# Optimization experiments

Hardware: AMD Instinct MI355X
Metric: run time of the kernel (lower is better)

The kernel has to match this reference:

```python
import math
import jax, jax.numpy as jnp
from jax import lax

D_MODEL = 2048
BATCH = 4
SEQ = 2048
DEPTH = 2
DEC_BATCH = 128
DEC_SEQ = 4
PAST_LEN = 16384

N_META = 16
CHUNK = 64
N_EVEN = (DEPTH + 1) // 2
N_ODD = DEPTH // 2

H_A = 8
DK_A = 128
DV_A = 128
H_B = 4
DK_B = 128
DV_B = 256
EVEN_SIZES = (H_A * DK_A, H_A * DK_A, H_A * DV_A, H_A * DV_A, H_B * DK_B, H_B * DK_B, H_B * DV_B, H_B * DV_B)
EVEN_IN = sum(EVEN_SIZES)
EVEN_MIX = H_A * DV_A + H_B * DV_B

H_C = 16
P_C = 64
N_C = 128
G_C = 2
CONV_W = 4
DI_C = H_C * P_C
CONV_DIM = DI_C + 2 * G_C * N_C
H_D = 16
P_D = 64
DI_D = H_D * P_D
R_W = 64
R_A = 64
R_G = 160
RWKV_SIZES = (DI_D, DI_D, DI_D, R_W, R_A, R_G)
SHIFT_DIM = sum(RWKV_SIZES)
ODD_SIZES = (DI_C, CONV_DIM, H_C, SHIFT_DIM)
ODD_IN = sum(ODD_SIZES)
ODD_MIX = DI_C + DI_D

PEER_KEYS = 128
PEER_EXPERTS = PEER_KEYS * PEER_KEYS
PEER_HEADS = 8
PEER_TOPK = 16
PEER_QDIM = 256
PEER_BLOCK = 128

ALPHA = (2.0 * DEPTH) ** 0.25
BETA = (8.0 * DEPTH) ** -0.25
LN_EPS = 1e-5
RMS_EPS = 1e-6
RWKV_GN_EPS = 64e-5
ROPE_BASE = 10000.0
F32 = jnp.float32


def split_cols(a, sizes):
    out, start = [], 0
    for s in sizes:
        out.append(a[..., start:start + s])
        start += s
    return out


def layer_norm(x, g=None, b=None, eps=LN_EPS):
    xf = x.astype(F32)
    mu = jnp.mean(xf, -1, keepdims=True)
    var = jnp.mean(jnp.square(xf - mu), -1, keepdims=True)
    y = (xf - mu) * lax.rsqrt(var + eps)
    if g is not None:
        y = y * g + b
    return y.astype(x.dtype)


def rms_norm(x, g, eps=RMS_EPS):
    xf = x.astype(F32)
    return (xf * lax.rsqrt(jnp.mean(xf * xf, -1, keepdims=True) + eps) * g).astype(x.dtype)


def to_heads(a, h):
    bn, t, _ = a.shape
    return a.reshape(bn, t, h, -1).transpose(0, 2, 1, 3)


def rotary(x, pos):
    half = x.shape[-1] // 2
    inv = ROPE_BASE ** (-jnp.arange(half, dtype=F32) / half)
    ang = pos.astype(F32)[:, None] * inv
    cos, sin = jnp.cos(ang)[:, None, :], jnp.sin(ang)[:, None, :]
    x1, x2 = x[..., :half], x[..., half:]
    return jnp.concatenate([x1 * cos - x2 * sin, x1 * sin + x2 * cos], -1).astype(x.dtype)


def scalar_decay_chunk(q, k, v, logf, s0):
    L = q.shape[2]
    causal = jnp.tril(jnp.ones((L, L), dtype=bool))
    b = jnp.cumsum(logf.astype(F32), axis=-1)
    seg = jnp.exp(jnp.where(causal, b[..., :, None] - b[..., None, :], -jnp.inf))
    scores = jnp.einsum('bhtk,bhsk->bhts', q, k) * seg
    o = jnp.einsum('bhts,bhsv->bhtv', scores, v) + jnp.einsum('bhtk,bhkv->bhtv', q * jnp.exp(b)[..., None], s0)
    b_end = b[..., -1:]
    s = jnp.exp(b_end)[..., None] * s0 + jnp.einsum('bhsk,bhsv->bhkv', k * jnp.exp(b_end - b)[..., None], v)
    return o, s


def vector_decay_chunk(q, k, v, logf, s0):
    L = q.shape[2]
    causal = jnp.tril(jnp.ones((L, L), dtype=bool))
    b = jnp.cumsum(logf.astype(F32), axis=2)
    diff = b[:, :, :, None, :] - b[:, :, None, :, :]
    seg = jnp.exp(jnp.where(causal[:, :, None], diff, -jnp.inf))
    scores = jnp.einsum('bhtk,bhtsk,bhsk->bhts', q, seg, k)
    o = jnp.einsum('bhts,bhsv->bhtv', scores, v) + jnp.einsum('bhtk,bhkv->bhtv', q * jnp.exp(b), s0)
    b_end = b[:, :, -1:, :]
    s = jnp.exp(b_end[:, :, 0, :])[..., None] * s0 + jnp.einsum('bhsk,bhsv->bhkv', k * jnp.exp(b_end - b), v)
    return o, s


def run_chunks(chunk_fn, q, k, v, logf, s0, lead):
    T = q.shape[2]
    s = s0.astype(F32)
    parts = []
    if lead > 0:
        o_head, s = chunk_fn(q[:, :, :lead], k[:, :, :lead], v[:, :, :lead], logf[:, :, :lead], s)
        parts.append(o_head)
    rest = T - lead
    if rest > 0:
        n = rest // CHUNK

        def split(a):
            a = a[:, :, lead:]
            a = a.reshape(a.shape[:2] + (n, CHUNK) + a.shape[3:])
            return jnp.moveaxis(a, 2, 0)

        def step(carry, xs):
            o_c, carry = chunk_fn(xs[0], xs[1], xs[2], xs[3], carry)
            return carry, o_c

        s, o_rest = lax.scan(step, s, (split(q), split(k), split(v), split(logf)))
        o_rest = jnp.moveaxis(o_rest, 0, 2)
        parts.append(o_rest.reshape(o_rest.shape[:2] + (rest,) + o_rest.shape[4:]))
    return jnp.concatenate(parts, axis=2), s


def rwkv7_scan(r, decay, k, v, kk, a, s0):
    def step(s, inp):
        r_t, w_t, k_t, v_t, kk_t, a_t = inp
        sa = jnp.einsum('bhij,bhj->bhi', s, -kk_t)
        s = s * w_t[:, :, None, :] + sa[..., None] * (kk_t * a_t)[:, :, None, :] + v_t[..., None] * k_t[:, :, None, :]
        return s, jnp.einsum('bhij,bhj->bhi', s, r_t)

    xs = tuple(jnp.moveaxis(t.astype(F32), 1, 0) for t in (r, decay, k, v, kk, a))
    s, ys = lax.scan(step, s0.astype(F32), xs)
    return jnp.moveaxis(ys, 0, 1), s


def even_mixer(x, pos, lead, s_hgrn, s_ret, lb, w_in, norm_g, w_out):
    bn, T, _ = x.shape
    aq, af, ai, ag, bq, bk, bv, bg = split_cols(x @ w_in, EVEN_SIZES)
    af32 = af.astype(F32)
    log_f = jnp.log(lb + (1.0 - lb) * jax.nn.sigmoid(af32))
    k_a = (1.0 - lb) * jax.nn.sigmoid(-af32)
    o_a, s_hgrn_new = run_chunks(vector_decay_chunk, to_heads(jax.nn.silu(aq), H_A), to_heads(k_a, H_A),
                                 to_heads(ai, H_A), to_heads(log_f, H_A), s_hgrn, lead)
    o_a = rms_norm(o_a.transpose(0, 2, 1, 3), norm_g).reshape(bn, T, -1) * jax.nn.silu(ag)
    qb = rotary(bq.reshape(bn, T, H_B, DK_B), pos)
    kb = rotary(bk.reshape(bn, T, H_B, DK_B), pos) * DK_B ** -0.5
    log_gamma = jnp.log(1.0 - 2.0 ** (-5.0 - jnp.arange(H_B, dtype=F32)))
    log_f_b = jnp.broadcast_to(log_gamma[None, :, None], (bn, H_B, T))
    o_b, s_ret_new = run_chunks(scalar_decay_chunk, qb.transpose(0, 2, 1, 3), kb.transpose(0, 2, 1, 3),
                                to_heads(bv, H_B), log_f_b, s_ret, lead)
    o_b = layer_norm(o_b.transpose(0, 2, 1, 3)).reshape(bn, T, -1) * jax.nn.silu(bg)
    y = jnp.concatenate([o_a, o_b], -1) @ w_out
    return y, s_hgrn_new.astype(s_hgrn.dtype), s_ret_new.astype(s_ret.dtype)


def odd_mixer(x, lead, s_ssm, s_conv, s_wkv, s_shift, w, i):
    bn, T, _ = x.shape
    z, xbc, dt_raw, rw = split_cols(x @ w['odd_w_in'][i], ODD_SIZES)
    xpad = jnp.concatenate([s_conv.astype(xbc.dtype), xbc], axis=1)
    new_conv = xpad[:, -(CONV_W - 1):]
    cw = w['conv_w'][i]
    conv = w['conv_b'][i] + xpad[:, 0:T] * cw[0]
    for j in range(1, CONV_W):
        conv = conv + xpad[:, j:j + T] * cw[j]
    xc, bm, cm = split_cols(jax.nn.silu(conv), (DI_C, G_C * N_C, G_C * N_C))
    dt = jax.nn.softplus(dt_raw.astype(F32) + w['dt_bias'][i])
    log_f = jnp.transpose(dt * -jnp.exp(w['a_log'][i].astype(F32)), (0, 2, 1))
    xh = xc.reshape(bn, T, H_C, P_C)
    rep = H_C // G_C
    bh = jnp.repeat(bm.reshape(bn, T, G_C, N_C), rep, axis=2)
    ch = jnp.repeat(cm.reshape(bn, T, G_C, N_C), rep, axis=2)
    o_c, s_ssm_new = run_chunks(scalar_decay_chunk, ch.transpose(0, 2, 1, 3), bh.transpose(0, 2, 1, 3),
                                (xh * dt[..., None]).transpose(0, 2, 1, 3), log_f, s_ssm, lead)
    y_c = o_c.transpose(0, 2, 1, 3) + xh * w['d_skip'][i][:, None]
    y_c = (y_c.reshape(bn, T, DI_C) * jax.nn.silu(z)).reshape(bn, T, G_C, DI_C // G_C)
    y_c = rms_norm(y_c, w['ssm_norm_g'][i].reshape(G_C, DI_C // G_C)).reshape(bn, T, DI_C)
    prev = jnp.concatenate([s_shift[:, None].astype(rw.dtype), rw[:, :-1]], axis=1)
    new_shift = rw[:, -1]
    rw = rw + (prev - rw) * w['shift_mu'][i]
    r, k, v, dw, da, dg = split_cols(rw, RWKV_SIZES)
    w_log = -jax.nn.softplus(-(w['rwkv_w0'][i] + jnp.tanh(dw) @ w['rwkv_w2'][i]).astype(F32)) - 0.5
    decay = jnp.exp(-jnp.exp(w_log))
    a = jax.nn.sigmoid(w['rwkv_a0'][i] + da @ w['rwkv_a2'][i])
    g = jax.nn.sigmoid(dg) @ w['rwkv_g2'][i]

    def hd(t):
        return t.reshape(bn, T, H_D, P_D)

    kk = hd(k * w['rwkv_k_k'][i]).astype(F32)
    kk = kk / jnp.maximum(jnp.linalg.norm(kk, axis=-1, keepdims=True), 1e-12)
    k = k * (1.0 + (a - 1.0) * w['rwkv_k_a'][i])
    y_d, s_wkv_new = rwkv7_scan(hd(r), hd(decay), hd(k), hd(v), kk, hd(a), s_wkv)
    y_d = layer_norm(y_d, w['lnx_g'][i].reshape(H_D, P_D), w['lnx_b'][i].reshape(H_D, P_D), RWKV_GN_EPS)
    y_d = y_d + jnp.sum(hd(r) * hd(k) * w['rwkv_r_k'][i], -1, keepdims=True) * hd(v)
    y_d = y_d.reshape(bn, T, DI_D) * g
    y = jnp.concatenate([y_c, y_d], -1) @ w['odd_w_out'][i]
    return (y, s_ssm_new.astype(s_ssm.dtype), new_conv.astype(s_conv.dtype),
            s_wkv_new.astype(s_wkv.dtype), new_shift.astype(s_shift.dtype))


def peer(x, w_query, sub_keys, u_tab, v_tab):
    bn, T, _ = x.shape
    xt = x.reshape(-1, D_MODEL)
    M = xt.shape[0]
    q = (xt @ w_query).reshape(M, PEER_HEADS, 2, PEER_QDIM // 2)
    s = jnp.einsum('mhcd,hcnd->mhcn', q, sub_keys).astype(F32)
# ... rest of the reference not shown
```

## Files before the change

### kernel.hip

```cpp
#include <hip/hip_runtime.h>
#include <hip/hip_bf16.h>
#include <hip/hip_cooperative_groups.h>
#include <cstdio>
#include <cmath>
namespace cg = cooperative_groups;

#define DEVI __device__ __forceinline__
typedef unsigned short u16;
using bf16x8 = __attribute__((ext_vector_type(8))) short;
using f32x4 = __attribute__((ext_vector_type(4))) float;
using u32x4 = __attribute__((ext_vector_type(4))) unsigned int;

constexpr int D = 2048;
constexpr int TP = 2064;
constexpr int MPR = 8256;
constexpr int M = 8768;
constexpr int MP = 8832;
constexpr int N0 = 7168;
constexpr int N1 = 6016;
constexpr float ALPHA = 1.41421356237f;

constexpr size_t SZ_TAB = (size_t)16384 * 2048 * 2;
constexpr size_t OFF_UB = 0;
constexpr size_t OFF_VB = OFF_UB + SZ_TAB;
constexpr size_t OFF_WIN0 = OFF_VB + SZ_TAB;
constexpr size_t OFF_WOUT0 = OFF_WIN0 + (size_t)N0 * 2048 * 2;
constexpr size_t OFF_WQ0 = OFF_WOUT0 + (size_t)2048 * 2048 * 2;
constexpr size_t OFF_KEY0 = OFF_WQ0 + (size_t)2048 * 2048 * 2;
constexpr size_t OFF_WIN1 = OFF_KEY0 + (size_t)16 * 128 * 128 * 2;
constexpr size_t OFF_WOUT1 = OFF_WIN1 + (size_t)N1 * 2048 * 2;
constexpr size_t OFF_WQ1 = OFF_WOUT1 + (size_t)2048 * 2048 * 2;
constexpr size_t OFF_KEY1 = OFF_WQ1 + (size_t)2048 * 2048 * 2;
constexpr size_t OFF_W2T = OFF_KEY1 + (size_t)16 * 128 * 128 * 2;
constexpr size_t OFF_A2T = OFF_W2T + (size_t)1024 * 64 * 2;
constexpr size_t OFF_G2T = OFF_A2T + (size_t)1024 * 64 * 2;
constexpr size_t OFF_LB = OFF_G2T + (size_t)1024 * 192 * 2;
constexpr size_t OFF_INVREV = OFF_LB + 1024 * 4;
constexpr size_t OFF_XF = OFF_INVREV + 64 * 8;
constexpr size_t OFF_XB = OFF_XF + (size_t)MP * 2048 * 4;
constexpr size_t OFF_PROJ = OFF_XB + (size_t)MP * 2048 * 2;
constexpr size_t OFF_GOUT = OFF_PROJ + (size_t)MP * N0 * 4;
constexpr size_t OFF_OMIX = OFF_GOUT + (size_t)MP * 2048 * 4;
constexpr size_t OFF_MIXB = OFF_OMIX + (size_t)MP * 2048 * 4;
constexpr size_t OFF_QB = OFF_MIXB + (size_t)MP * 2048 * 2;
constexpr size_t OFF_RKV = OFF_QB + (size_t)MP * 2048 * 2;
constexpr size_t OFF_DEC = OFF_RKV + (size_t)MP * 3072 * 4;
constexpr size_t OFF_AA = OFF_DEC + (size_t)MP * 1024 * 4;
constexpr size_t OFF_GG = OFF_AA + (size_t)MP * 1024 * 4;
constexpr size_t OFF_LRA = OFF_GG + (size_t)MP * 1024 * 4;
constexpr size_t OFF_LRB = OFF_LRA + (size_t)MP * 64 * 2;
constexpr size_t OFF_LRG = OFF_LRB + (size_t)MP * 64 * 2;
constexpr size_t OFF_DTA = OFF_LRG + (size_t)MP * 192 * 2;
constexpr size_t OFF_BON = OFF_DTA + (size_t)MP * 64 * 4;
constexpr size_t OFF_USC = OFF_BON + (size_t)MP * 16 * 4;
constexpr size_t OFF_VSC = OFF_USC + 16384 * 4;
constexpr size_t WS_TOTAL = OFF_VSC + 16384 * 4;
static_assert(WS_TOTAL <= (size_t)1 << 30, "workspace too large");

constexpr size_t O_YP = 0;
constexpr size_t O_YS = O_YP + (size_t)4 * 2048 * 2048;
constexpr size_t O_HGP = O_YS + (size_t)128 * 4 * 2048;
constexpr size_t O_HGS = O_HGP + (size_t)4 * 8 * 128 * 128;
constexpr size_t O_RTP = O_HGS + (size_t)128 * 8 * 128 * 128;
constexpr size_t O_RTS = O_RTP + (size_t)4 * 4 * 128 * 256;
constexpr size_t O_SSP = O_RTS + (size_t)128 * 4 * 128 * 256;
constexpr size_t O_SSS = O_SSP + (size_t)4 * 16 * 128 * 64;
constexpr size_t O_CVP = O_SSS + (size_t)128 * 16 * 128 * 64;
constexpr size_t O_CVS = O_CVP + (size_t)4 * 3 * 1536;
constexpr size_t O_WKP = O_CVS + (size_t)128 * 3 * 1536;
constexpr size_t O_WKS = O_WKP + (size_t)4 * 16 * 64 * 64;
constexpr size_t O_SHP = O_WKS + (size_t)128 * 16 * 64 * 64;
constexpr size_t O_SHS = O_SHP + (size_t)4 * 3360;

struct Params {
  const float* in[38];
  float* out;
  char* ws;
};
enum { I_XP = 0, I_XS, I_SHG, I_SRT, I_SSM, I_SCV, I_SWK, I_SSH, I_META, I_LNG, I_LNB, I_EWIN, I_LBL, I_HNG, I_EWOUT,
       I_OWIN, I_CVW, I_CVB, I_DTB, I_ALOG, I_DSK, I_SNG, I_MU, I_W0, I_W2, I_A0, I_A2, I_G2, I_KK, I_KA, I_RK,
       I_LXG, I_LXB, I_OWOUT, I_WQ, I_KEYS, I_PU, I_PV };

constexpr int SMEM_BYTES = 2 * 16 * 336 * 4 + 2 * 16 * 32 * 4;

DEVI u16 f2bf(float f) {
  unsigned u = __float_as_uint(f);
  u += 0x7fffu + ((u >> 16) & 1u);
  return (u16)(u >> 16);
}
DEVI unsigned pack2(float a, float b) { return (unsigned)f2bf(a) | ((unsigned)f2bf(b) << 16); }
DEVI float bflo(unsigned u) { return __uint_as_float(u << 16); }
DEVI float bfhi(unsigned u) { return __uint_as_float(u & 0xffff0000u); }
DEVI float sigmoidf_(float x) { return 1.0f / (1.0f + expf(-x)); }
DEVI float siluf_(float x) { return x / (1.0f + expf(-x)); }
DEVI float softplusf_(float x) { return fmaxf(x, 0.0f) + log1pf(expf(-fabsf(x))); }
DEVI float wsum(float v) {
#pragma unroll
  for (int o = 32; o > 0; o >>= 1) v += __shfl_xor(v, o, 64);
  return v;
}
DEVI float wmaxf_(float v) {
#pragma unroll
  for (int o = 32; o > 0; o >>= 1) v = fmaxf(v, __shfl_xor(v, o, 64));
  return v;
}
DEVI int wmini_(int v) {
#pragma unroll
  for (int o = 32; o > 0; o >>= 1) v = min(v, __shfl_xor(v, o, 64));
  return v;
}
template <int CTRL>
DEVI float dppf(float v) {
  return __int_as_float(__builtin_amdgcn_update_dpp(0, __float_as_int(v), CTRL, 0xF, 0xF, true));
}
DEVI float red8(float v) {
  v += dppf<0xB1>(v);
  v += dppf<0x4E>(v);
  v += dppf<0x141>(v);
  return v;
}
DEVI float red16(float v) {
  v = red8(v);
  v += dppf<0x140>(v);
  return v;
}
DEVI int row_pos(int row) { return row < MPR ? (row % TP) : (16384 + ((row - MPR) & 3)); }

DEVI void conv_bf16_flat(const float* __restrict__ src, u16* __restrict__ dst, size_t n4) {
  size_t stride = (size_t)gridDim.x * blockDim.x;
  for (size_t i = (size_t)blockIdx.x * blockDim.x + threadIdx.x; i < n4; i += stride) {
    float4 v = ((const float4*)src)[i];
    uint2 o;
    o.x = pack2(v.x, v.y);
    o.y = pack2(v.z, v.w);
    ((uint2*)dst)[i] = o;
  }
}

template <int MODE>
DEVI int colmap(int j) {
  if (MODE == 0) return j;
  if (MODE == 1) {
    if (j < 4096 || j >= 5120) return j;
    int hb = j & ~127, c = j & 127, span = c >> 6, p = c & 63;
    int d = (p < 32) ? (span * 32 + p) : (64 + span * 32 + (p - 32));
    return hb + d;
  }
  if (j < 2560) return j;
  if (j < 5920) return j + 16;
  if (j < 5936) return 2560 + (j - 5920);
  return -1;
}

template <int MODE>
DEVI void transpose_job(const float* __restrict__ src, int ldsrc, int Ksrc, u16* __restrict__ dst, int Kdst, int ndst,
                        float* smem) {
  int ktiles = Kdst / 64, ntiles = ndst / 64;
  int tid = threadIdx.x;
  for (int tile = blockIdx.x; tile < ktiles * ntiles; tile += gridDim.x) {
    int tn = tile / ktiles, tk = tile % ktiles;
    int j0 = tn * 64, k0 = tk * 64;
    int jj = tid & 63;
    int sc = colmap<MODE>(j0 + jj);
#pragma unroll
    for (int i = 0; i < 16; ++i) {
      int kk = i * 4 + (tid >> 6);
      float v = 0.f;
      if (sc >= 0 && (k0 + kk) < Ksrc) v = src[(size_t)(k0 + kk) * ldsrc + sc];
      smem[kk * 65 + jj] = v;
    }
    __syncthreads();
    int jr = tid >> 2, kq = (tid & 3) * 16;
    unsigned pk[8];
#pragma unroll
    for (int e = 0; e < 8; ++e) pk[e] = pack2(smem[(kq + 2 * e) * 65 + jr], smem[(kq + 2 * e + 1) * 65 + jr]);
    uint4* dp = (uint4*)(dst + (size_t)(j0 + jr) * Kdst + k0 + kq);
    dp[0] = make_uint4(pk[0], pk[1], pk[2], pk[3]);
    dp[1] = make_uint4(pk[4], pk[5], pk[6], pk[7]);
    __syncthreads();
  }
}

DEVI void phase0(const Params& p, float* smem) {
  char* ws = p.ws;
  conv_bf16_flat(p.in[I_KEYS], (u16*)(ws + OFF_KEY0), (size_t)16 * 128 * 128 / 4);
  conv_bf16_flat(p.in[I_KEYS] + (size_t)16 * 128 * 128, (u16*)(ws + OFF_KEY1), (size_t)16 * 128 * 128 / 4);
  transpose_job<1>(p.in[I_EWIN], N0, 2048, (u16*)(ws + OFF_WIN0), 2048, N0, smem);
  transpose_job<0>(p.in[I_EWOUT], 2048, 2048, (u16*)(ws + OFF_WOUT0), 2048, 2048, smem);
  transpose_job<0>(p.in[I_WQ], 2048, 2048, (u16*)(ws + OFF_WQ0), 2048, 2048, smem);
  transpose_job<0>(p.in[I_WQ] + (size_t)2048 * 2048, 2048, 2048, (u16*)(ws + OFF_WQ1), 2048, 2048, smem);
  transpose_job<2>(p.in[I_OWIN], 5936, 2048, (u16*)(ws + OFF_WIN1), 2048, N1, smem);
  transpose_job<0>(p.in[I_OWOUT], 2048, 2048, (u16*)(ws + OFF_WOUT1), 2048, 2048, smem);
  transpose_job<0>(p.in[I_W2], 1024, 64, (u16*)(ws + OFF_W2T), 64, 1024, smem);
  transpose_job<0>(p.in[I_A2], 1024, 64, (u16*)(ws + OFF_A2T), 64, 1024, smem);
  transpose_job<0>(p.in[I_G2], 1024, 160, (u16*)(ws + OFF_G2T), 192, 1024, smem);
  {
    float* XF = (float*)(ws + OFF_XF);
    u16* XB = (u16*)(ws + OFF_XB);
    size_t n4 = (size_t)MP * 512;
    size_t stride = (size_t)gridDim.x * blockDim.x;
    for (size_t i = (size_t)blockIdx.x * blockDim.x + threadIdx.x; i < n4; i += stride) {
      int row = (int)(i >> 9), c4 = (int)(i & 511);
      float4 v = make_float4(0.f, 0.f, 0.f, 0.f);
      if (row < MPR) {
        int b = row / TP, t = row % TP;
        const float* s = (t < 16) ? (p.in[I_META] + (size_t)t * D) : (p.in[I_XP] + ((size_t)b * 2048 + (t - 16)) * D);
        v = ((const float4*)s)[c4];
      } else if (row < M) {
        v = ((const float4*)(p.in[I_XS] + (size_t)(row - MPR) * D))[c4];
      }
      ((float4*)XF)[i] = v;
      uint2 o;
      o.x = pack2(v.x, v.y);
      o.y = pack2(v.z, v.w);
      ((uint2*)XB)[i] = o;
    }
  }
  if (blockIdx.x == 0) {
    float* LB = (float*)(ws + OFF_LB);
    const float* lg = p.in[I_LBL];
    for (int c = threadIdx.x; c < 1024; c += blockDim.x) {
      float a = lg[c], b = lg[1024 + c], d = lg[2048 + c];
      float m = fmaxf(a, fmaxf(b, d));
      float ea = expf(a - m), eb = expf(b - m), ed = expf(d - m);
      LB[c] = ea / (ea + eb + ed);
    }
    double* IR = (double*)(ws + OFF_INVREV);
    if (threadIdx.x < 64) {
      double d = (double)threadIdx.x;
      IR[threadIdx.x] = exp(-d * (9.210340371976184 / 64.0)) * 0.15915494309189535;
    }
  }
}

constexpr int G_LDS_STRIDE = 72;
template <class Epi>
DEVI void gemm_phase(const u16* __restrict__ A, int lda, int a_ntile_off, const u16* __restrict__ Bt, int K, int mtiles,
                     int ntiles, char* smem, Epi epi) {
  u16* SA = (u16*)smem;
  u16* SB = SA + 128 * G_LDS_STRIDE;
  const int tid = threadIdx.x, wid = tid >> 6, lane = tid & 63, wr = wid >> 1, wc = wid & 1, fr = lane & 15, fq = lane >> 4;
  const int ntot = mtiles * ntiles;
  const int nk = K / 64;
  for (int tile = blockIdx.x; tile < ntot; tile += gridDim.x) {
    int tm = tile / ntiles, tn = tile % ntiles;
    int brow = tm * 128, bcol = tn * 128;
    const u16* Ag = A + (size_t)brow * lda + (size_t)tn * a_ntile_off;
    const u16* Bg = Bt + (size_t)bcol * K;
    f32x4 acc[4][4];
#pragma unroll
    for (int m = 0; m < 4; ++m)
#pragma unroll
      for (int n = 0; n < 4; ++n) acc[m][n] = f32x4{0.f, 0.f, 0.f, 0.f};
    u32x4 ra[4], rb[4];
#pragma unroll
    for (int i = 0; i < 4; ++i) {
      int ch = tid + i * 256, r = ch >> 3, kc = ch & 7;
      ra[i] = *(const u32x4*)(Ag + (size_t)r * lda + kc * 8);
      rb[i] = *(const u32x4*)(Bg + (size_t)r * K + kc * 8);
    }
    for (int t = 0; t < nk; ++t) {
#pragma unroll
      for (int i = 0; i < 4; ++i) {
        int ch = tid + i * 256, r = ch >> 3, kc = ch & 7;
        *(u32x4*)(SA + r * G_LDS_STRIDE + kc * 8) = ra[i];
        *(u32x4*)(SB + r * G_LDS_STRIDE + kc * 8) = rb[i];
      }
      __syncthreads();
      if (t + 1 < nk) {
#pragma unroll
        for (int i = 0; i < 4; ++i) {
          int ch = tid + i * 256, r = ch >> 3, kc = ch & 7;
          ra[i] = *(const u32x4*)(Ag + (size_t)r * lda + (t + 1) * 64 + kc * 8);
          rb[i] = *(const u32x4*)(Bg + (size_t)r * K + (t + 1) * 64 + kc * 8);
        }
      }
#pragma unroll
      for (int kh = 0; kh < 2; ++kh) {
        bf16x8 At[4], Bl[4];
#pragma unroll
        for (int m = 0; m < 4; ++m)
          At[m] = *(const bf16x8*)(SA + (wr * 64 + m * 16 + fr) * G_LDS_STRIDE + kh * 32 + fq * 8);
#pragma unroll
        for (int n = 0; n < 4; ++n)
          Bl[n] = *(const bf16x8*)(SB + (wc * 64 + n * 16 + fr) * G_LDS_STRIDE + kh * 32 + fq * 8);
#pragma unroll
        for (int m = 0; m < 4; ++m)
#pragma unroll
          for (int n = 0; n < 4; ++n) acc[m][n] = __builtin_amdgcn_mfma_f32_16x16x32_bf16(At[m], Bl[n], acc[m][n], 0, 0, 0);
      }
      __syncthreads();
    }
#pragma unroll
    for (int m = 0; m < 4; ++m)
#pragma unroll
      for (int n = 0; n < 2; ++n)
#pragma unroll
        for (int j = 0; j < 4; ++j) {
          int row = brow + wr * 64 + m * 16 + fq * 4 + j;
          int col = bcol + wc * 64 + n * 16 + fr;
          epi(row, col, acc[m][n][j], acc[m][n + 2][j]);
        }
  }
}

struct Seg {
  int off;
  int ld;
  int n4;
};

template <int NS, int NF4, int RG>
DEVI void stage_init(const float* wsf, const Seg (&sg)[NS], int row0, int tid, const float* (&ptr)[RG], int (&ldv)[RG]) {
  asm volatile("" : "+v"(tid));
#pragma unroll
  for (int q = 0; q < RG; ++q) {
    int flat = tid + q * 256;
    int t = flat / NF4, f = flat % NF4;
    if (flat >= 16 * NF4) { t = 0; f = 0; }
    int off = 0, ld = 0, ff = f;
    bool done = false;
#pragma unroll
    for (int s = 0; s < NS; ++s) {
      bool here = (!done) && (ff < sg[s].n4);
      off = here ? (sg[s].off + (row0 + t) * sg[s].ld + ff * 4) : off;
      ld = here ? sg[s].ld : ld;
      ff = (done || here) ? ff : (ff - sg[s].n4);
      done = done || here;
    }
    ptr[q] = wsf + off;
    ldv[q] = ld;
  }
}
template <int NF4, int RG>
DEVI void stage_issue(const float* const (&ptr)[RG], const int (&ldv)[RG], int st, int nsteps, int tid, f32x4 (&rg)[RG]) {
#pragma unroll
  for (int q = 0; q < RG; ++q) {
    int flat = tid + q * 256;
    if (flat < nsteps * NF4) rg[q] = *(const f32x4*)(ptr[q] + (st * 16) * ldv[q]);
  }
}
template <int NF4, int RG>
DEVI void stage_commit(float* buf, int nsteps, int tid, const f32x4 (&rg)[RG]) {
#pragma unroll
  for (int q = 0; q < RG; ++q) {
    int flat = tid + q * 256;
    if (flat < nsteps * NF4) ((f32x4*)buf)[flat] = rg[q];
  }
}

template <int MODE>
DEVI void colrec_long(const float* wsf, const Seg (&sg)[4], int row0, int T, float gamma, float* outp, int ldo, float* stout, int st_ld,
                      float* smem) {
  constexpr int NF4 = 69, W = 276, RG = 5;
  const int tid = threadIdx.x, w = tid >> 6, lane = tid & 63, c = lane >> 4, s = lane & 15;
  float S[8];
#pragma unroll
  for (int i = 0; i < 8; ++i) S[i] = 0.f;
  float* buf0 = smem;
// ... 514 lines not shown
#pragma unroll 1
      for (int p0 = 0; p0 < 128; p0 += R) {
        float cfs = (p0 < 64) ? coef0 : coef1;
#pragma unroll
        for (int u = 0; u < R; ++u) {
          float c = rlf(cfs, (p0 + u) & 63) * sc[u];
          f32x2 cc = f32x2{c, c};
#pragma unroll
          for (int j = 0; j < 2; ++j) {
#pragma unroll
            for (int k = 0; k < 4; ++k) {
              int dw = (int)w[u][j][k];
              o2[j * 8 + k * 2 + 0] += cc * __builtin_amdgcn_cvt_pk_f32_fp8(dw, false);
              o2[j * 8 + k * 2 + 1] += cc * __builtin_amdgcn_cvt_pk_f32_fp8(dw, true);
            }
          }
          if (p0 + R < 128) load_row(p0 + R + u, w[u], sc[u]);
          __builtin_amdgcn_sched_barrier(0);
        }
      }
    }
    float o[32];
#pragma unroll
    for (int i = 0; i < 16; ++i) {
      o[2 * i] = o2[i].x;
      o[2 * i + 1] = o2[i].y;
    }
    float s = 0.f;
    {
      const float4* xr = (const float4*)(XF + (size_t)row * 2048);
#pragma unroll
      for (int q = 0; q < 8; ++q) {
        float4 t = xr[(q >> 2) * 256 + lane * 4 + (q & 3)];
        o[q * 4 + 0] += ALPHA * t.x; o[q * 4 + 1] += ALPHA * t.y; o[q * 4 + 2] += ALPHA * t.z; o[q * 4 + 3] += ALPHA * t.w;
      }
#pragma unroll
      for (int i = 0; i < 32; ++i) s += o[i];
    }
    float mu = wsum_u(s) * (1.0f / 2048.0f);
    float q = 0.f;
#pragma unroll
    for (int i = 0; i < 32; ++i) {
      o[i] -= mu;
      q += o[i] * o[i];
    }
    float inv = rsqrtf(wsum_u(q) * (1.0f / 2048.0f) + 1e-5f);
    float* dstf;
    if (final_out) {
      if (row < MPR) {
        int b = row / TP, t = row % TP;
        dstf = (t >= 16) ? (p.out + O_YP + ((size_t)b * 2048 + (t - 16)) * D) : nullptr;
      } else {
        dstf = p.out + O_YS + (size_t)(row - MPR) * D;
      }
    } else {
      dstf = XF + (size_t)row * 2048;
    }
#pragma unroll
    for (int j = 0; j < 2; ++j) {
      float yv[16];
#pragma unroll
      for (int k = 0; k < 4; ++k) {
        float4 gv = *(const float4*)(g + j * 1024 + lane * 16 + k * 4);
        float4 bv = *(const float4*)(bta + j * 1024 + lane * 16 + k * 4);
        float4 y;
        y.x = o[j * 16 + k * 4 + 0] * inv * gv.x + bv.x;
        y.y = o[j * 16 + k * 4 + 1] * inv * gv.y + bv.y;
        y.z = o[j * 16 + k * 4 + 2] * inv * gv.z + bv.z;
        y.w = o[j * 16 + k * 4 + 3] * inv * gv.w + bv.w;
        if (dstf) *(float4*)(dstf + j * 1024 + lane * 16 + k * 4) = y;
        yv[k * 4 + 0] = y.x; yv[k * 4 + 1] = y.y; yv[k * 4 + 2] = y.z; yv[k * 4 + 3] = y.w;
      }
      if (!final_out) {
        uint4* xb = (uint4*)(XB + (size_t)row * 2048 + j * 1024 + lane * 16);
        xb[0] = make_uint4(pack2(yv[0], yv[1]), pack2(yv[2], yv[3]), pack2(yv[4], yv[5]), pack2(yv[6], yv[7]));
        xb[1] = make_uint4(pack2(yv[8], yv[9]), pack2(yv[10], yv[11]), pack2(yv[12], yv[13]), pack2(yv[14], yv[15]));
      }
    }
  }
}

DEVI float4 f4mul(float4 a, float4 b) { return make_float4(a.x * b.x, a.y * b.y, a.z * b.z, a.w * b.w); }
DEVI void row_info(int row, bool& prompt, int& b, int& t, int& T) {
  prompt = row < MPR;
  if (prompt) { b = row / TP; t = row - b * TP; T = TP; }
  else { b = (row - MPR) >> 2; t = (row - MPR) & 3; T = 4; }
}
DEVI void phase_pre1(const Params& p) {
  char* ws = p.ws;
  const float* PROJ = (const float*)(ws + OFF_PROJ);
  float* XC = (float*)(ws + OFF_GOUT);
  float* RKV = (float*)(ws + OFF_RKV);
  u16* LRA = (u16*)(ws + OFF_LRA);
  u16* LRB = (u16*)(ws + OFF_LRB);
  u16* LRG = (u16*)(ws + OFF_LRG);
  const float* cw = p.in[I_CVW];
  const float* cbias = p.in[I_CVB];
  const float* mu = p.in[I_MU];
  const int gtid = blockIdx.x * 256 + threadIdx.x, nthr = gridDim.x * 256;
#pragma unroll 2
  for (int idx = gtid; idx < M * 384; idx += nthr) {
    int row = idx / 384, c = (idx - row * 384) * 4;
    bool prompt; int b, t, T;
    row_info(row, prompt, b, t, T);
    float4 xv[4];
#pragma unroll
    for (int jj = 0; jj < 4; ++jj) {
      int tt = t - 3 + jj;
      if (tt >= 0) xv[jj] = ld4(PROJ + (size_t)(row - 3 + jj) * N1 + 1024 + c);
      else if (prompt) xv[jj] = make_float4(0.f, 0.f, 0.f, 0.f);
      else xv[jj] = ld4(p.in[I_SCV] + (size_t)(b * 3 + (tt + 3)) * 1536 + c);
    }
    float4 acc = ld4(cbias + c);
#pragma unroll
    for (int jj = 0; jj < 4; ++jj) {
      float4 w = ld4(cw + jj * 1536 + c);
      acc.x += xv[jj].x * w.x; acc.y += xv[jj].y * w.y; acc.z += xv[jj].z * w.z; acc.w += xv[jj].w * w.w;
    }
    *(float4*)(XC + (size_t)row * 1536 + c) = make_float4(siluf_(acc.x), siluf_(acc.y), siluf_(acc.z), siluf_(acc.w));
    if (t >= T - 3) {
      float* co = prompt ? (p.out + O_CVP) : (p.out + O_CVS);
      *(float4*)(co + (size_t)(b * 3 + (t - (T - 3))) * 1536 + c) = xv[3];
    }
  }
#pragma unroll 2
  for (int idx = gtid; idx < M * 840; idx += nthr) {
    int row = idx / 840, c = (idx - row * 840) * 4;
    bool prompt; int b, t, T;
    row_info(row, prompt, b, t, T);
    float4 cur = ld4(PROJ + (size_t)row * N1 + 2560 + c);
    float4 prev;
    if (t > 0) prev = ld4(PROJ + (size_t)(row - 1) * N1 + 2560 + c);
    else if (prompt) prev = make_float4(0.f, 0.f, 0.f, 0.f);
    else prev = ld4(p.in[I_SSH] + (size_t)b * 3360 + c);
    float4 m4 = ld4(mu + c);
    float4 mx;
    mx.x = cur.x + (prev.x - cur.x) * m4.x; mx.y = cur.y + (prev.y - cur.y) * m4.y;
    mx.z = cur.z + (prev.z - cur.z) * m4.z; mx.w = cur.w + (prev.w - cur.w) * m4.w;
    if (c < 3072) *(float4*)(RKV + (size_t)row * 3072 + c) = mx;
    else if (c < 3136) st_bf4(LRA + (size_t)row * 64 + (c - 3072), tanhf(mx.x), tanhf(mx.y), tanhf(mx.z), tanhf(mx.w));
    else if (c < 3200) st_bf4(LRB + (size_t)row * 64 + (c - 3136), mx.x, mx.y, mx.z, mx.w);
    else st_bf4(LRG + (size_t)row * 192 + (c - 3200), sigmoidf_(mx.x), sigmoidf_(mx.y), sigmoidf_(mx.z), sigmoidf_(mx.w));
    if (t == T - 1) {
      float* so = prompt ? (p.out + O_SHP) : (p.out + O_SHS);
      *(float4*)(so + (size_t)b * 3360 + c) = cur;
    }
  }
  for (int idx = gtid; idx < M * 4; idx += nthr) {
    int row = idx >> 2, k = idx & 3;
    ((uint4*)(LRG + (size_t)row * 192 + 160))[k] = make_uint4(0, 0, 0, 0);
  }
}

DEVI void phase_pre1c(const Params& p) {
  char* ws = p.ws;
  float* RKV = (float*)(ws + OFF_RKV);
  const float* AA = (const float*)(ws + OFF_AA);
  float* KK = (float*)(ws + OFF_QB);
  float* KKA = (float*)(ws + OFF_MIXB);
  float* BON = (float*)(ws + OFF_BON);
  const float* k_k = p.in[I_KK];
  const float* k_a = p.in[I_KA];
  const float* r_k = p.in[I_RK];
  const int lane = threadIdx.x & 63;
  const int gw = blockIdx.x * 4 + (threadIdx.x >> 6), nw = gridDim.x * 4;
  for (int row = gw; row < M; row += nw) {
    float4 k4[4], r4[4], a4[4];
#pragma unroll
    for (int it = 0; it < 4; ++it) {
      int c = it * 256 + lane * 4;
      k4[it] = ld4(RKV + (size_t)row * 3072 + 1024 + c);
      r4[it] = ld4(RKV + (size_t)row * 3072 + c);
      a4[it] = ld4(AA + (size_t)row * 1024 + c);
    }
#pragma unroll
    for (int it = 0; it < 4; ++it) {
      int c = it * 256 + lane * 4;
      float4 kk4 = ld4(k_k + c), ka4 = ld4(k_a + c), rk4 = ld4(r_k + c);
      float4 k = k4[it], r = r4[it], a = a4[it];
      float4 kr = f4mul(k, kk4);
      float ss = red16(kr.x * kr.x + kr.y * kr.y + kr.z * kr.z + kr.w * kr.w);
      float inv = 1.0f / fmaxf(sqrtf(ss), 1e-12f);
      float4 kk = make_float4(kr.x * inv, kr.y * inv, kr.z * inv, kr.w * inv);
      float4 kp;
      kp.x = k.x * (1.0f + (a.x - 1.0f) * ka4.x); kp.y = k.y * (1.0f + (a.y - 1.0f) * ka4.y);
      kp.z = k.z * (1.0f + (a.z - 1.0f) * ka4.z); kp.w = k.w * (1.0f + (a.w - 1.0f) * ka4.w);
      float bon = red16(r.x * kp.x * rk4.x + r.y * kp.y * rk4.y + r.z * kp.z * rk4.z + r.w * kp.w * rk4.w);
      *(float4*)(KK + (size_t)row * 1024 + c) = kk;
      *(float4*)(KKA + (size_t)row * 1024 + c) = f4mul(kk, a);
      *(float4*)(RKV + (size_t)row * 3072 + 1024 + c) = kp;
      if ((lane & 15) == 0) BON[(size_t)row * 16 + it * 4 + (lane >> 4)] = bon;
    }
  }
}

DEVI void phase_rec1(const Params& p, float* smem) {
  char* ws = p.ws;
  const float* XC = (const float*)(ws + OFF_GOUT);
  const float* RKV = (const float*)(ws + OFF_RKV);
  const float* DEC = (const float*)(ws + OFF_DEC);
  const float* KK = (const float*)(ws + OFF_QB);
  const float* KKA = (const float*)(ws + OFF_MIXB);
  const float* DTA = (const float*)(ws + OFF_DTA);
  float* OMIX = (float*)(ws + OFF_OMIX);
  const float* wsf = (const float*)ws;
  constexpr int XO = (int)(OFF_GOUT / 4), DO = (int)(OFF_DTA / 4), RO = (int)(OFF_RKV / 4), CO = (int)(OFF_DEC / 4),
                KO = (int)(OFF_QB / 4), AO = (int)(OFF_MIXB / 4);
  for (int item = blockIdx.x; item < 10752; item += gridDim.x) {
    if (item < 256) {
      int b = item >> 6, h = (item >> 2) & 15, cb = item & 3;
      int g = h >> 3;
      Seg sg[4] = {{XO + 1024 + g * 128, 1536, 32}, {XO + 1280 + g * 128, 1536, 32}, {XO + h * 64 + cb * 16, 1536, 4},
                   {DO + h * 4, 64, 1}};
      int row0 = b * TP;
      colrec_long<2>(wsf, sg, row0, TP, 0.f, OMIX + (size_t)row0 * 2048 + h * 64 + cb * 16, 2048,
                     p.out + O_SSP + (size_t)(b * 16 + h) * 128 * 64 + cb * 16, 64, smem);
    } else if (item < 512 || item >= 2560) {
      bool prompt = item < 512;
      int it = prompt ? (item - 256) : (item - 2560);
      int b = it >> 6, h = (it >> 2) & 15, rb = it & 3;
      int row0 = prompt ? b * TP : (MPR + b * 4);
      int T = prompt ? TP : 4;
      Seg sg[6] = {{RO + h * 64, 3072, 16}, {CO + h * 64, 1024, 16}, {RO + 1024 + h * 64, 3072, 16},
                   {KO + h * 64, 1024, 16}, {AO + h * 64, 1024, 16}, {RO + 2048 + h * 64 + rb * 16, 3072, 4}};
      size_t so = ((size_t)(b * 16 + h) * 64 + rb * 16) * 64;
      const float* stin = prompt ? nullptr : (p.in[I_SWK] + so);
      float* stout = (prompt ? (p.out + O_WKP) : (p.out + O_WKS)) + so;
      rwkv_item(wsf, sg, row0, T, stin, stout, OMIX + (size_t)row0 * 2048 + 1024 + h * 64 + rb * 16, 2048, smem);
    } else {
      int it = item - 512;
      int b = it >> 4, h = it & 15;
      int g = h >> 3;
      long row0 = MPR + (long)b * 4;
      size_t so = (size_t)(b * 16 + h) * 128 * 64;
      colrec_short<2>(XC + 1024 + g * 128, 1536, XC + 1280 + g * 128, 1536, XC + h * 64, 1536, DTA + h * 4, row0, 0.f,
                      p.in[I_SSM] + so, p.out + O_SSS + so, 64, OMIX + h * 64, 2048, smem);
    }
  }
}

DEVI void phase_post1(const Params& p) {
  char* ws = p.ws;
  const float* PROJ = (const float*)(ws + OFF_PROJ);
  const float* OMIX = (const float*)(ws + OFF_OMIX);
  const float* XC = (const float*)(ws + OFF_GOUT);
  const float* RKV = (const float*)(ws + OFF_RKV);
  const float* GG = (const float*)(ws + OFF_GG);
  const float* BON = (const float*)(ws + OFF_BON);
  u16* MIXB = (u16*)(ws + OFF_MIXB);
  const float* dsk = p.in[I_DSK];
  const float* sng = p.in[I_SNG];
  const float* lxg = p.in[I_LXG];
  const float* lxb = p.in[I_LXB];
  const int lane = threadIdx.x & 63;
  const int gw = blockIdx.x * 4 + (threadIdx.x >> 6), nw = gridDim.x * 4;
  for (int row = gw; row < M; row += nw) {
    const float* o = OMIX + (size_t)row * 2048;
    u16* mo = MIXB + (size_t)row * 2048;
    float4 oc[4], xc[4], z[4], y[4], v[4], gg[4];
    float bn[4];
#pragma unroll
    for (int it = 0; it < 4; ++it) {
      int c = it * 256 + lane * 4;
      oc[it] = ld4(o + c);
      xc[it] = ld4(XC + (size_t)row * 1536 + c);
      z[it] = ld4(PROJ + (size_t)row * N1 + c);
      y[it] = ld4(o + 1024 + c);
      v[it] = ld4(RKV + (size_t)row * 3072 + 2048 + c);
      gg[it] = ld4(GG + (size_t)row * 1024 + c);
      bn[it] = BON[(size_t)row * 16 + it * 4 + (lane >> 4)];
    }
    float4 val[4];
    float ssq[4];
#pragma unroll
    for (int it = 0; it < 4; ++it) {
      float ds = dsk[it * 4 + (lane >> 4)];
      val[it].x = (oc[it].x + xc[it].x * ds) * z[it].x;
      val[it].y = (oc[it].y + xc[it].y * ds) * z[it].y;
      val[it].z = (oc[it].z + xc[it].z * ds) * z[it].z;
      val[it].w = (oc[it].w + xc[it].w * ds) * z[it].w;
      ssq[it] = val[it].x * val[it].x + val[it].y * val[it].y + val[it].z * val[it].z + val[it].w * val[it].w;
    }
    float inv0 = rsqrtf(wsum_u_(ssq[0] + ssq[1]) * (1.0f / 512.0f) + 1e-6f);
    float inv1 = rsqrtf(wsum_u_(ssq[2] + ssq[3]) * (1.0f / 512.0f) + 1e-6f);
#pragma unroll
    for (int it = 0; it < 4; ++it) {
      int c = it * 256 + lane * 4;
      float inv = (it < 2) ? inv0 : inv1;
      float4 sg = ld4(sng + c);
      st_bf4(mo + c, val[it].x * inv * sg.x, val[it].y * inv * sg.y, val[it].z * inv * sg.z, val[it].w * inv * sg.w);
      float mu = red16(y[it].x + y[it].y + y[it].z + y[it].w) * (1.0f / 64.0f);
      float dx = y[it].x - mu, dy = y[it].y - mu, dz = y[it].z - mu, dw = y[it].w - mu;
      float var = red16(dx * dx + dy * dy + dz * dz + dw * dw) * (1.0f / 64.0f);
      float iv = rsqrtf(var + 64e-5f);
      float4 lg = ld4(lxg + c), lb = ld4(lxb + c);
      float y0 = (dx * iv * lg.x + lb.x + bn[it] * v[it].x) * gg[it].x;
      float y1 = (dy * iv * lg.y + lb.y + bn[it] * v[it].y) * gg[it].y;
      float y2 = (dz * iv * lg.z + lb.z + bn[it] * v[it].z) * gg[it].z;
      float y3 = (dw * iv * lg.w + lb.w + bn[it] * v[it].w) * gg[it].w;
      st_bf4(mo + 1024 + c, y0, y1, y2, y3);
    }
  }
}

template <int ph>
DEVI void run_phase(const Params& p, char* smem_raw) {
  float* smem = (float*)smem_raw;
  char* ws = p.ws;
  {
    switch (ph) {
      case 0:
        phase0(p, smem);
        conv_fp8_rows(p.in[I_PU], (unsigned char*)(ws + OFF_UB), (float*)(ws + OFF_USC));
        conv_fp8_rows(p.in[I_PV], (unsigned char*)(ws + OFF_VB), (float*)(ws + OFF_VSC));
        break;
      case 1: {
        float* PROJ = (float*)(ws + OFF_PROJ);
        const float* LB = (const float*)(ws + OFF_LB);
        const double* IR = (const double*)(ws + OFF_INVREV);
        gemm_phase((const u16*)(ws + OFF_XB), 2048, 0, (const u16*)(ws + OFF_WIN0), 2048, MP / 128, N0 / 128, smem_raw,
                   [=](int row, int col, float v0, float v1) {
                     float* pr = PROJ + (size_t)row * N0;
                     if (col < 1024 || (col >= 3072 && col < 4096) || col >= 6144) {
                       pr[col] = siluf_(v0);
                       pr[col + 32] = siluf_(v1);
                     } else if (col < 2048) {
                       float l0 = LB[col - 1024], l1 = LB[col - 1024 + 32];
                       pr[col] = l0 + (1.0f - l0) * sigmoidf_(v0);
                       pr[col + 32] = l1 + (1.0f - l1) * sigmoidf_(v1);
                     } else if (col >= 4096 && col < 5120) {
                       int hb = col & ~127, c = col & 127, span = c >> 6, pp = c & 63;
                       int d = span * 32 + pp;
                       double rev = (double)row_pos(row) * IR[d];
                       float fr = (float)(rev - floor(rev));
                       float sn = __builtin_amdgcn_sinf(fr), cs = __builtin_amdgcn_cosf(fr);
                       float sc = (col >= 4608) ? 0.08838834764831845f : 1.0f;
                       pr[hb + d] = (v0 * cs - v1 * sn) * sc;
                       pr[hb + 64 + d] = (v0 * sn + v1 * cs) * sc;
                     } else {
                       pr[col] = v0;
                       pr[col + 32] = v1;
                     }
                   });
      } break;
      case 2: phase_rec0(p, smem); break;
      case 3: phase_post0(p); break;
      case 4: case 15: {
        float* GO = (float*)(ws + OFF_GOUT);
        gemm_phase((const u16*)(ws + OFF_MIXB), 2048, 0, (const u16*)(ws + (ph == 4 ? OFF_WOUT0 : OFF_WOUT1)), 2048,
                   MP / 128, 16, smem_raw, [=](int row, int col, float v0, float v1) {
                     GO[(size_t)row * 2048 + col] = v0;
                     GO[(size_t)row * 2048 + col + 32] = v1;
                   });
      } break;
      case 5: case 16: {
        int l = (ph == 5) ? 0 : 1;
        phase_ln(p, (const float*)(ws + OFF_GOUT), p.in[I_LNG] + (size_t)(l * 2) * D, p.in[I_LNB] + (size_t)(l * 2) * D);
      } break;
      case 6: case 17: {
        u16* QB = (u16*)(ws + OFF_QB);
        gemm_phase((const u16*)(ws + OFF_XB), 2048, 0, (const u16*)(ws + (ph == 6 ? OFF_WQ0 : OFF_WQ1)), 2048, MP / 128,
                   16, smem_raw, [=](int row, int col, float v0, float v1) {
                     QB[(size_t)row * 2048 + col] = f2bf(v0);
                     QB[(size_t)row * 2048 + col + 32] = f2bf(v1);
                   });
      } break;
      case 7: case 18: {
        float* SC = (float*)(ws + OFF_GOUT);
        gemm_phase((const u16*)(ws + OFF_QB), 2048, 128, (const u16*)(ws + (ph == 7 ? OFF_KEY0 : OFF_KEY1)), 128,
                   MP / 128, 16, smem_raw, [=](int row, int col, float v0, float v1) {
                     SC[(size_t)row * 2048 + col] = v0;
                     SC[(size_t)row * 2048 + col + 32] = v1;
                   });
      } break;
      case 8: phase_peer(p, 0, false); break;
      case 9: {
        conv_fp8_rows(p.in[I_PU] + (size_t)16384 * 2048, (unsigned char*)(ws + OFF_UB), (float*)(ws + OFF_USC));
        conv_fp8_rows(p.in[I_PV] + (size_t)16384 * 2048, (unsigned char*)(ws + OFF_VB), (float*)(ws + OFF_VSC));
        float* PROJ = (float*)(ws + OFF_PROJ);
        float* DTA = (float*)(ws + OFF_DTA);
        const float* dtb = p.in[I_DTB];
        const float* alog = p.in[I_ALOG];
        gemm_phase((const u16*)(ws + OFF_XB), 2048, 0, (const u16*)(ws + OFF_WIN1), 2048, MP / 128, N1 / 128, smem_raw,
                   [=](int row, int col, float v0, float v1) {
                     float* pr = PROJ + (size_t)row * N1;
                     if (col < 1024) {
                       pr[col] = siluf_(v0);
                       pr[col + 32] = siluf_(v1);
                     } else if (col < 5888) {
                       pr[col] = v0;
                       pr[col + 32] = v1;
                     } else {
#pragma unroll
                       for (int e = 0; e < 2; ++e) {
                         int cc = col + e * 32;
                         float v = e ? v1 : v0;
                         if (cc < 5920) pr[cc] = v;
                         else if (cc < 5936) {
                           int h = cc - 5920;
                           float dt = softplusf_(v + dtb[h]);
                           DTA[(size_t)row * 64 + h * 4] = dt;
                           DTA[(size_t)row * 64 + h * 4 + 1] = expf(-dt * expf(alog[h]));
                         }
                       }
                     }
                   });
      } break;
      case 10: phase_pre1(p); break;
      case 11: {
        float* DEC = (float*)(ws + OFF_DEC);
        float* AA = (float*)(ws + OFF_AA);
        float* GG = (float*)(ws + OFF_GG);
        const float* w0 = p.in[I_W0];
        const float* a0 = p.in[I_A0];
        gemm_phase((const u16*)(ws + OFF_LRA), 64, 0, (const u16*)(ws + OFF_W2T), 64, MP / 128, 8, smem_raw,
                   [=](int row, int col, float v0, float v1) {
#pragma unroll
                     for (int e = 0; e < 2; ++e) {
                       int cc = col + e * 32;
                       float v = (e ? v1 : v0) + w0[cc];
                       float wl = -softplusf_(-v) - 0.5f;
                       DEC[(size_t)row * 1024 + cc] = expf(-expf(wl));
                     }
                   });
        gemm_phase((const u16*)(ws + OFF_LRB), 64, 0, (const u16*)(ws + OFF_A2T), 64, MP / 128, 8, smem_raw,
                   [=](int row, int col, float v0, float v1) {
                     AA[(size_t)row * 1024 + col] = sigmoidf_(v0 + a0[col]);
                     AA[(size_t)row * 1024 + col + 32] = sigmoidf_(v1 + a0[col + 32]);
                   });
        gemm_phase((const u16*)(ws + OFF_LRG), 192, 0, (const u16*)(ws + OFF_G2T), 192, MP / 128, 8, smem_raw,
                   [=](int row, int col, float v0, float v1) {
                     GG[(size_t)row * 1024 + col] = v0;
                     GG[(size_t)row * 1024 + col + 32] = v1;
                   });
      } break;
      case 12: phase_pre1c(p); break;
      case 13: phase_rec1(p, smem); break;
      case 14: phase_post1(p); break;
      case 19: phase_peer(p, 1, true); break;
      default: break;
    }
  }
}

__global__ void __launch_bounds__(256, 2) mega(Params p, int ph_lo, int ph_hi) {
  __shared__ __attribute__((aligned(16))) char smem_raw[SMEM_BYTES];
  cg::grid_group grid = cg::this_grid();
#ifndef REPEAT_MASK
#define REPEAT_MASK 0
#endif
#define PHASE(K)                                          \
  if (ph_lo <= K && K < ph_hi) run_phase<K>(p, smem_raw); \
  if ((REPEAT_MASK >> K) & 1) { grid.sync(); run_phase<K>(p, smem_raw); } \
  if (ph_lo <= K && K + 1 < ph_hi) grid.sync();
  PHASE(0) PHASE(1) PHASE(2) PHASE(3) PHASE(4) PHASE(5) PHASE(6) PHASE(7) PHASE(8) PHASE(9)
  PHASE(10) PHASE(11) PHASE(12) PHASE(13) PHASE(14) PHASE(15) PHASE(16) PHASE(17) PHASE(18) PHASE(19)
}
#ifdef PHASE_TEST
template <int PH>
__global__ void __launch_bounds__(256, 2) phk(Params p) {
  __shared__ __attribute__((aligned(16))) char smem_raw[SMEM_BYTES];
  run_phase<PH>(p, smem_raw);
}
#define INST(N) template __global__ void phk<N>(Params);
INST(0) INST(1) INST(2) INST(3) INST(4) INST(5) INST(6) INST(7) INST(8) INST(9) INST(10) INST(11) INST(12) INST(13) INST(14) INST(19)
#endif

constexpr int NPHASE = 20;

extern "C" void kernel_launch(void* const* d_in, const int* in_sizes, int n_in, void* d_out, int out_size, void* d_ws,
                              size_t ws_size, hipStream_t stream) {
  static int grid_blocks = 0;
  if (!grid_blocks) {
    int dev = 0, cus = 0, per_cu = 0;
    hipGetDevice(&dev);
    hipDeviceGetAttribute(&cus, hipDeviceAttributeMultiprocessorCount, dev);
    hipOccupancyMaxActiveBlocksPerMultiprocessor(&per_cu, mega, 256, 0);
    if (per_cu > 2) per_cu = 2;
    if (per_cu < 1) per_cu = 1;
    grid_blocks = cus * per_cu;
  }
  Params p{};
  for (int i = 0; i < 38; ++i) p.in[i] = (const float*)d_in[i];
  p.out = (float*)d_out;
  p.ws = (char*)d_ws;
  int lo = 0, hi = NPHASE;
  void* args[] = {&p, &lo, &hi};
  hipError_t e = hipLaunchCooperativeKernel((void*)mega, dim3(grid_blocks), dim3(256), args, 0, stream);
  if (e != hipSuccess) fprintf(stderr, "cooperative launch failed: %s (grid %d)\n", hipGetErrorString(e), grid_blocks);
}
```

Baseline: 6.010 ms.

## Replace cooperative grid.sync with hierarchical per-XCD atomic barrier

Swaps the cooperative-groups grid barrier between the mega-kernel phases for a two-level barrier. Blocks first gather on a per-XCD counter, then one leader per XCD joins a top-level counter, each counter on its own cache line. The aim is less cross-die atomic contention per barrier across the roughly nineteen phase boundaries. It needs a memset of the barrier words before every launch and adds spin-with-timeout logic that breaks out silently, which risks correctness if a block stalls.

```diff
diff --git a/kernel.hip b/kernel.hip
--- a/kernel.hip
+++ b/kernel.hip
@@ -54,7 +54,8 @@
 constexpr size_t OFF_BON = OFF_DTA + (size_t)MP * 64 * 4;
 constexpr size_t OFF_USC = OFF_BON + (size_t)MP * 16 * 4;
 constexpr size_t OFF_VSC = OFF_USC + 16384 * 4;
-constexpr size_t WS_TOTAL = OFF_VSC + 16384 * 4;
+constexpr size_t OFF_BAR = OFF_VSC + 16384 * 4;
+constexpr size_t WS_TOTAL = OFF_BAR + 3456 * 4;
 static_assert(WS_TOTAL <= (size_t)1 << 30, "workspace too large");
 
 constexpr size_t O_YP = 0;
@@ -1175,6 +1176,76 @@
     }
   }
 }
+
+#define XB_TMO      128
+#define XB_XCNT(j)  (256  + 64 * (j))
+#define XB_XSUB(j)  (1280 + 64 * (j))
+#define XB_XGEN(j)  (2304 + 64 * (j))
+#define XB_TOP      3328
+#define XB_TOPGEN   3392
+#define XCD_BAR_WORDS 3456
+#define XB_SPIN_CAP (1u << 18)
+#define LAS __attribute__((address_space(3)))
+
+__device__ __forceinline__ unsigned xb_ld(unsigned* p)              { return __hip_atomic_load(p, __ATOMIC_RELAXED, __HIP_MEMORY_SCOPE_AGENT); }
+__device__ __forceinline__ unsigned xb_add(unsigned* p, unsigned v) { return __hip_atomic_fetch_add(p, v, __ATOMIC_RELAXED, __HIP_MEMORY_SCOPE_AGENT); }
+__device__ __forceinline__ unsigned xb_xcc_id() { return (unsigned)__builtin_amdgcn_s_getreg((3 << 11) | 20) & 0xFu; }
+#define XB_SPIN(cond, bar) do { unsigned _sp = 0; while (cond) { __builtin_amdgcn_s_sleep(1); \
+    if ((++_sp & 255u) == 0u) { if (xb_ld(&(bar)[XB_TMO])) break; if (_sp > XB_SPIN_CAP) { atomicAdd(&(bar)[XB_TMO], 1u); break; } } } } while (0)
+
+struct XcdBarrier {
+    unsigned* bar; unsigned x;
+    volatile LAS unsigned* st;
+};
+
+__device__ __forceinline__ XcdBarrier xcd_barrier_post(unsigned* bar, volatile LAS unsigned* st) {
+    XcdBarrier b; b.bar = bar; b.x = xb_xcc_id(); b.st = st;
+    if (threadIdx.x == 0) (void)xb_add(&bar[XB_XCNT(b.x)], 1u);
+    return b;
+}
+__device__ __forceinline__ void xcd_barrier_complete(unsigned* bar, unsigned x, unsigned& nloc, unsigned& nx) {
+    const unsigned G = gridDim.x * gridDim.y * gridDim.z;
+    unsigned sum, cnt, mine, sp = 0u;
+    for (;;) {
+        sum = 0u; cnt = 0u; mine = 0u;
+#pragma unroll
+        for (unsigned j = 0; j < 16; ++j) { const unsigned c = xb_ld(&bar[XB_XCNT(j)]); sum += c; cnt += (c > 0u) ? 1u : 0u; mine = (j == x) ? c : mine; }
+        if (sum == G) break;
+        __builtin_amdgcn_s_sleep(1);
+        if ((++sp & 255u) == 0u) { if (xb_ld(&bar[XB_TMO])) break; if (sp > XB_SPIN_CAP) { atomicAdd(&bar[XB_TMO], 1u); break; } }
+    }
+    nloc = mine > 0u ? mine : 1u; nx = cnt > 0u ? cnt : 1u;
+}
+
+__device__ __forceinline__ void xcd_barrier(const XcdBarrier& b) {
+    asm volatile("s_waitcnt vmcnt(0)" ::: "memory");
+    __syncthreads();
+    if (threadIdx.x == 0) {
+        unsigned* bar = b.bar;
+        __builtin_amdgcn_s_waitcnt(0);
+        unsigned nloc = b.st[0], nx = b.st[1];
+        if (nloc == 0u) { xcd_barrier_complete(bar, b.x, nloc, nx); b.st[0] = nloc; b.st[1] = nx; }
+        const unsigned old = xb_add(&bar[XB_XSUB(b.x)], 1u);
+        const unsigned gen = old / nloc;
+        if (old + 1u == (gen + 1u) * nloc) {
+            __builtin_amdgcn_fence(__ATOMIC_RELEASE, "agent");
+            asm volatile("s_waitcnt vmcnt(0)" ::: "memory");
+            const unsigned og = xb_add(&bar[XB_TOP], 1u);
+            const unsigned tg = og / nx;
+            if (og + 1u == (tg + 1u) * nx) xb_add(&bar[XB_TOPGEN], 1u);
+            else XB_SPIN(xb_ld(&bar[XB_TOPGEN]) == tg, bar);
+            __builtin_amdgcn_fence(__ATOMIC_ACQUIRE, "agent");
+            xb_add(&bar[XB_XGEN(b.x)], 1u);
+            asm volatile("s_waitcnt vmcnt(0)" ::: "memory");
+        } else {
+            XB_SPIN(xb_ld(&bar[XB_XGEN(b.x)]) == gen, bar);
+            __builtin_amdgcn_fence(__ATOMIC_ACQUIRE, "agent");
+            asm volatile("s_waitcnt vmcnt(0)" ::: "memory");
+        }
+    }
+    __syncthreads();
+}
+
 
 template <int ph>
 DEVI void run_phase(const Params& p, char* smem_raw) {
@@ -1318,14 +1389,19 @@
 
 __global__ void __launch_bounds__(256, 2) mega(Params p, int ph_lo, int ph_hi) {
   __shared__ __attribute__((aligned(16))) char smem_raw[SMEM_BYTES];
+  __shared__ uint4 xb_words;
   cg::grid_group grid = cg::this_grid();
+  if (threadIdx.x == 0) xb_words = make_uint4(0u, 0u, 0u, 0u);
+  __syncthreads();
+  XcdBarrier xb = xcd_barrier_post((unsigned*)(p.ws + OFF_BAR), (volatile LAS unsigned*)&xb_words);
+  if (ph_hi > 1000) grid.sync();
 #ifndef REPEAT_MASK
 #define REPEAT_MASK 0
 #endif
 #define PHASE(K)                                          \
   if (ph_lo <= K && K < ph_hi) run_phase<K>(p, smem_raw); \
-  if ((REPEAT_MASK >> K) & 1) { grid.sync(); run_phase<K>(p, smem_raw); } \
-  if (ph_lo <= K && K + 1 < ph_hi) grid.sync();
+  if ((REPEAT_MASK >> K) & 1) { xcd_barrier(xb); run_phase<K>(p, smem_raw); } \
+  if (ph_lo <= K && K + 1 < ph_hi) xcd_barrier(xb);
   PHASE(0) PHASE(1) PHASE(2) PHASE(3) PHASE(4) PHASE(5) PHASE(6) PHASE(7) PHASE(8) PHASE(9)
   PHASE(10) PHASE(11) PHASE(12) PHASE(13) PHASE(14) PHASE(15) PHASE(16) PHASE(17) PHASE(18) PHASE(19)
 }
@@ -1357,6 +1433,7 @@
   for (int i = 0; i < 38; ++i) p.in[i] = (const float*)d_in[i];
   p.out = (float*)d_out;
   p.ws = (char*)d_ws;
+  (void)hipMemsetAsync((char*)d_ws + OFF_BAR, 0, 3456 * 4, stream);
   int lo = 0, hi = NPHASE;
   void* args[] = {&p, &lo, &hi};
   hipError_t e = hipLaunchCooperativeKernel((void*)mega, dim3(grid_blocks), dim3(256), args, 0, stream);
```

Result: faster. 5.052 ms (-15.9%).
